# Kernel optimization log

Measured on AMD Instinct MI355X. Metric: run time of the kernel, lower is better.

The kernel has to match this reference:

```python
"""One inference step (DEPTH layers) of a hybrid decoder trunk with Hymba-style parallel head groups.

Each layer has two sub-layers, both adaLN-modulated by a per-sequence conditioning vector c:
  1. mixing sub-layer: RMSNorm -> adaLN shift/scale -> ONE combined input projection whose columns are
     partitioned between a GLA group (gated linear attention, 4 heads, dk=64, dv=128, low-rank rank-16 gate,
     chunked but exactly per-token causal) and a short-conv group (LFM2-style y = B * conv3(C * h), 512 channels),
     outputs concatenated -> ONE output projection -> adaLN gate -> residual add.
  2. channel sub-layer: RMSNorm -> adaLN shift/scale -> squared-ReLU MLP (4*D) -> adaLN gate -> residual add.
A final RMSNorm is applied to the residual stream.

Inputs:
  x_prompt    (BATCH, SEQ, D_MODEL)          new prompt sequences, positions 0..SEQ-1
  x_sample    (DEC_BATCH, DEC_SEQ, D_MODEL)  new tokens of running sequences, positions PAST_LEN..PAST_LEN+DEC_SEQ-1
  state_gla   (DEPTH, DEC_BATCH, GLA_HEADS, GLA_DK, GLA_DV)  GLA recurrent matrix state after PAST_LEN tokens
  state_conv  (DEPTH, DEC_BATCH, CONV_K-1, CONV_CH)           last CONV_K-1 rows of the conv input C*h
  c_prompt    (BATCH, D_MODEL), c_sample (DEC_BATCH, D_MODEL) conditioning vectors
  weights stacked over a leading DEPTH axis, plus final_g (D_MODEL,)
Returns the tuple
  (y_prompt          (BATCH, SEQ, D_MODEL),
   y_sample          (DEC_BATCH, DEC_SEQ, D_MODEL),
   new_gla_prompt    (DEPTH, BATCH, GLA_HEADS, GLA_DK, GLA_DV),
   new_conv_prompt   (DEPTH, BATCH, CONV_K-1, CONV_CH),
   new_gla_sample    (DEPTH, DEC_BATCH, GLA_HEADS, GLA_DK, GLA_DV),
   new_conv_sample   (DEPTH, DEC_BATCH, CONV_K-1, CONV_CH))
"""
import math
import jax, jax.numpy as jnp
from jax import lax
import numpy as np

D_MODEL = 1024
BATCH = 8
SEQ = 2048
DEPTH = 1
DEC_BATCH = 128
DEC_SEQ = 8

MIX_WIDTH = D_MODEL
GLA_WIDTH = MIX_WIDTH // 2
CONV_CH = MIX_WIDTH - GLA_WIDTH
GLA_HEADS = 4
GLA_DV = GLA_WIDTH // GLA_HEADS
GLA_DK = GLA_DV // 2
GLA_KW = GLA_HEADS * GLA_DK
GATE_RANK = 16
GATE_NORM = 16.0
GLA_CHUNK = 16
CONV_K = 3
D_FF = 4 * D_MODEL
N_MOD = 6
EPS = 1e-6
IN_SIZES = (GLA_KW, GLA_KW, GLA_WIDTH, GATE_RANK, GLA_WIDTH, CONV_CH, CONV_CH, CONV_CH)
D_IN_PROJ = 2 * GLA_KW + 2 * GLA_WIDTH + GATE_RANK + 3 * CONV_CH


def rmsnorm(x, g):
    xf = x.astype(jnp.float32)
    y = xf * lax.rsqrt(jnp.mean(xf * xf, axis=-1, keepdims=True) + EPS)
    return (y * g.astype(jnp.float32)).astype(x.dtype)


def gla_recurrence(q, k, v, logd, s0):
    """Exact per-token GLA recurrence S_t = diag(a_t) S_{t-1} + k_t^T v_t, o_t = q_t S_t,
    evaluated in chunks with an intra-chunk causal mask.
    q, k, logd: (b, L, h, dk); v: (b, L, h, dv); s0: (b, h, dk, dv). Returns o (b, L, h, dv), S_final."""
    b, L, h, dk = q.shape
    dv = v.shape[-1]
    c = math.gcd(L, GLA_CHUNK)
    n = L // c

    def blocks(t):
        return t.astype(jnp.float32).reshape(b, n, c, h, t.shape[-1]).transpose(1, 0, 3, 2, 4)

    mask = jnp.tril(jnp.ones((c, c), dtype=bool))

    def step(S, inp):
        qc, kc, vc, gc = inp
        cum = jnp.cumsum(gc, axis=-2)
        last = cum[..., -1:, :]
        q_in = qc * jnp.exp(cum)
        k_in = kc * jnp.exp(-cum)
        k_out = kc * jnp.exp(last - cum)
        att = jnp.where(mask, jnp.einsum('bhtd,bhsd->bhts', q_in, k_in), 0.0)
        o = jnp.einsum('bhts,bhsv->bhtv', att, vc) + jnp.einsum('bhtd,bhdv->bhtv', q_in, S)
        S = jnp.exp(last[..., 0, :])[..., None] * S + jnp.einsum('bhsd,bhsv->bhdv', k_out, vc)
        return S, o

    S, o = lax.scan(step, s0.astype(jnp.float32), (blocks(q), blocks(k), blocks(v), blocks(logd)))
    o = o.transpose(1, 0, 3, 2, 4).reshape(b, L, h, dv)
    return o, S


def mixer(h, gla_state, conv_state, w_in, w_gate_up, b_gate, gla_norm_g, w_conv, w_out):
    b, L, _ = h.shape
    proj = h @ w_in
    idx = np.cumsum(IN_SIZES)[:-1].tolist()
    q, k, v, gz, r, bg, cg, hin = jnp.split(proj, idx, axis=-1)
    logd = jax.nn.log_sigmoid((gz @ w_gate_up + b_gate).astype(jnp.float32)) / GATE_NORM
    q = q.reshape(b, L, GLA_HEADS, GLA_DK) * (GLA_DK ** -0.5)
    k = k.reshape(b, L, GLA_HEADS, GLA_DK)
    v = v.reshape(b, L, GLA_HEADS, GLA_DV)
    logd = logd.reshape(b, L, GLA_HEADS, GLA_DK)
    o, gla_new = gla_recurrence(q, k, v, logd, gla_state)
    o = rmsnorm(o.astype(h.dtype), gla_norm_g.reshape(GLA_HEADS, GLA_DV))
    o = o.reshape(b, L, GLA_WIDTH) * jax.nn.silu(r)
    u = cg * hin
    u_full = jnp.concatenate([conv_state.astype(u.dtype), u], axis=1)
    z = sum(w_conv[j] * u_full[:, j:j + L] for j in range(CONV_K))
    yc = bg * z
    conv_new = u_full[:, -(CONV_K - 1):]
    out = jnp.concatenate([o, yc], axis=-1) @ w_out
    return out, gla_new, conv_new


def layer(x, c, gla_state, conv_state, w_ada, b_ada, norm1_g, w_in, w_gate_up, b_gate, gla_norm_g,
          w_conv, w_out, norm2_g, w_up, w_down):
    mod = (jax.nn.silu(c) @ w_ada + b_ada)[:, None, :]
    sh1, sc1, g1, sh2, sc2, g2 = jnp.split(mod, N_MOD, axis=-1)
    h = rmsnorm(x, norm1_g) * (1 + sc1) + sh1
    m, gla_new, conv_new = mixer(h, gla_state, conv_state, w_in, w_gate_up, b_gate, gla_norm_g, w_conv, w_out)
    x = x + g1 * m
    h = rmsnorm(x, norm2_g) * (1 + sc2) + sh2
    f = jnp.square(jax.nn.relu(h @ w_up)) @ w_down
    x = x + g2 * f
    return x, gla_new, conv_new


def setup_inputs(seed: int = 0) -> dict:
    key = jax.random.key(seed)
    ks = jax.random.split(key, 24)
    nrm = lambda k, s, sc: jax.random.normal(k, s, jnp.float32) * sc
    return {
        "x_prompt": nrm(ks[0], (BATCH, SEQ, D_MODEL), 1.0),
        "x_sample": nrm(ks[1], (DEC_BATCH, DEC_SEQ, D_MODEL), 1.0),
        "state_gla": nrm(ks[2], (DEPTH, DEC_BATCH, GLA_HEADS, GLA_DK, GLA_DV), 0.3),
        "state_conv": nrm(ks[3], (DEPTH, DEC_BATCH, CONV_K - 1, CONV_CH), 1.0),
        "c_prompt": nrm(ks[4], (BATCH, D_MODEL), 1.0),
        "c_sample": nrm(ks[5], (DEC_BATCH, D_MODEL), 1.0),
        "w_ada": nrm(ks[6], (DEPTH, D_MODEL, N_MOD * D_MODEL), 0.5 * D_MODEL ** -0.5),
        "b_ada": nrm(ks[7], (DEPTH, N_MOD * D_MODEL), 0.02),
        "norm1_g": 1.0 + nrm(ks[8], (DEPTH, D_MODEL), 0.02),
        "w_in": nrm(ks[9], (DEPTH, D_MODEL, D_IN_PROJ), D_MODEL ** -0.5),
        "w_gate_up": nrm(ks[10], (DEPTH, GATE_RANK, GLA_KW), GATE_RANK ** -0.5),
        "b_gate": nrm(ks[11], (DEPTH, GLA_KW), 0.02),
        "gla_norm_g": 1.0 + nrm(ks[12], (DEPTH, GLA_WIDTH), 0.02),
        "w_conv": nrm(ks[13], (DEPTH, CONV_K, CONV_CH), CONV_K ** -0.5),
        "w_out": nrm(ks[14], (DEPTH, MIX_WIDTH, D_MODEL), MIX_WIDTH ** -0.5),
        "norm2_g": 1.0 + nrm(ks[15], (DEPTH, D_MODEL), 0.02),
        "w_up": nrm(ks[16], (DEPTH, D_MODEL, D_FF), D_MODEL ** -0.5),
        "w_down": nrm(ks[17], (DEPTH, D_FF, D_MODEL), D_FF ** -0.5),
        "final_g": 1.0 + nrm(ks[18], (D_MODEL,), 0.02),
    }


def reference(x_prompt, x_sample, state_gla, state_conv, c_prompt, c_sample, w_ada, b_ada, norm1_g, w_in,
              w_gate_up, b_gate, gla_norm_g, w_conv, w_out, norm2_g, w_up, w_down, final_g):
    xp, xs = x_prompt, x_sample
    bp = x_prompt.shape[0]
    gla_p, conv_p, gla_s, conv_s = [], [], [], []
    for l in range(DEPTH):
        lw = (w_ada[l], b_ada[l], norm1_g[l], w_in[l], w_gate_up[l], b_gate[l], gla_norm_g[l],
              w_conv[l], w_out[l], norm2_g[l], w_up[l], w_down[l])
        zero_gla = jnp.zeros((bp, GLA_HEADS, GLA_DK, GLA_DV), jnp.float32)
        zero_conv = jnp.zeros((bp, CONV_K - 1, CONV_CH), x_prompt.dtype)
        xp, sg, sc = layer(xp, c_prompt, zero_gla, zero_conv, *lw)
        gla_p.append(sg)
        conv_p.append(sc)
        xs, sg, sc = layer(xs, c_sample, state_gla[l], state_conv[l], *lw)
        gla_s.append(sg)
        conv_s.append(sc)
    y_prompt = rmsnorm(xp, final_g)
    y_sample = rmsnorm(xs, final_g)
    new_gla_prompt = jnp.stack(gla_p)
    new_conv_prompt = jnp.stack(conv_p)
    new_gla_sample = jnp.stack(gla_s)
    new_conv_sample = jnp.stack(conv_s)
    return (y_prompt, y_sample, new_gla_prompt, new_conv_prompt, new_gla_sample, new_conv_sample)
```

## Files before the change

kernel.hip:

```cpp
#include <hip/hip_runtime.h>
#include <hip/hip_cooperative_groups.h>
#include <cstdio>
#include <cstdint>
namespace cg = cooperative_groups;
namespace pg8 {
#define PG8_LAS __attribute__((address_space(3)))
typedef unsigned short bf16_t;
typedef short bf16x8 __attribute__((ext_vector_type(8)));
typedef float f32x4 __attribute__((ext_vector_type(4)));
typedef unsigned u32x4 __attribute__((ext_vector_type(4)));
constexpr int BM = 256, BK = 64, HALF = 128, HTB = HALF * BK * 2  , STAGE_BYTES = 8 * HTB, NXCD = 8, WGM = 8;

__host__ __device__ __forceinline__ int lds_byte(int r, int c) { const int st = (r >> 4) * 2 + (c >> 5), rr = r & 15, cc = c & 31, ob = rr * 64 + cc * 2; return st * 1024 + (ob ^ (((ob >> 9) & 1) << 5)); }
__host__ __device__ __forceinline__ void stage_rc(int b, int& R, int& C) { const int st = b / 1024, sb = b % 1024, swz = sb ^ (((sb >> 9) & 1) << 5); R = (st >> 1) * 16 + swz / 64; C = (st & 1) * 32 + (swz % 64) / 2; }
__host__ __device__ __forceinline__ int perm32(int rho) { const int n = rho >> 4, i = rho & 15; return 8 * (i >> 2) + 4 * n + (i & 3); }

struct Unit { int pm, pn, kof; };
struct Gemm { const bf16_t* A; const bf16_t* Bt; int M, N, K, ld; };

struct StaticOrder {
    int nM, nN, nwg, G, c;
    __host__ __device__ void init(int M, int N, int G_, int c_) { nM = M / BM; nN = N / BM; nwg = nM * nN; G = G_; c = c_; }
    __host__ __device__ bool next(int i, Unit& u) const {
        const long L = (long)i * G + c; if (L >= nwg) return false;
        int wgid = (int)L; { const int q = nwg / NXCD, r = nwg % NXCD, xcd = wgid % NXCD, off = wgid / NXCD; wgid = (xcd < r ? xcd * (q + 1) : r * (q + 1) + (xcd - r) * q) + off; }
        const int nig = WGM * nN, gid = wgid / nig, fm = gid * WGM, gsz = (nM - fm) < WGM ? (nM - fm) : WGM;
        u.pm = fm + ((wgid % nig) % gsz); u.pn = (wgid % nig) / gsz; u.kof = 0; return true;
    }
    __device__ __forceinline__ void a_ready(const Unit&) const {}
    __device__ __forceinline__ void done(const Unit&) const {}
};

struct SplitOrder {
    int pm0, nN, nsplit, kslice, nitems, G, c;
    __host__ __device__ void init(int pm0_, int npm, int nN_, int nsplit_, int kslice_, int G_, int c_) { pm0 = pm0_; nN = nN_; nsplit = nsplit_; kslice = kslice_; nitems = npm * nN_ * nsplit_; G = G_; c = c_; }
    __host__ __device__ bool next(int i, Unit& u) const { const long L = (long)i * G + c; if (L >= nitems) return false; const int l = (int)L, ks = l % nsplit, t = l / nsplit; u.pn = t % nN; u.pm = pm0 + t / nN; u.kof = ks * kslice; return true; }
    __device__ __forceinline__ void a_ready(const Unit&) const {}
    __device__ __forceinline__ void done(const Unit&) const {}
};

__device__ __forceinline__ unsigned cvt_pk_bf16(float lo, float hi) { unsigned r; asm volatile("v_cvt_pk_bf16_f32 %0, %1, %2" : "=v"(r) : "v"(lo), "v"(hi)); return r; }
template <class Epi, class Sched, bool ALIGN_EPI = false, bool SP2 = false>
__device__ __forceinline__ void gemm_phase(PG8_LAS unsigned char* lds, const Gemm g, const Sched& S, const Epi& E) {
    const int tid = threadIdx.x, wid = __builtin_amdgcn_readfirstlane(tid >> 6), lane = tid & 63, wr = wid >> 2, wc = wid & 3, fr = lane & 15, fq = lane >> 4;
    const int K = g.ld, nt = g.K / BK;
    unsigned voffA[2], voffB[2];
#pragma unroll
    for (int i = 0; i < 2; ++i) { int R, C; stage_rc(tid * 16 + i * 8192, R, C); const int Rb = Epi::PERM ? ((R & ~31) + perm32(R & 31)) : R;
        voffA[i] = (unsigned)(R * K + C) * 2u; voffB[i] = (unsigned)(Rb * K + C) * 2u; }
    const size_t kstep = (size_t)(BK * 2);
    const size_t hstep = (size_t)HALF * K * 2;
    const size_t tstep = 2 * hstep;
    const unsigned ldsw = (unsigned)wid * 1024u;
    const int aoff = lds_byte(wr * 64 + fr, fq * 8), boff = lds_byte(wc * 32 + fr, fq * 8);
#define PG8_SA(b, h) (((b) * 2 + (h)) * HTB)
#define PG8_SB(b, h) ((4 + (b) * 2 + (h)) * HTB)
#define PG8_STAGE(bufoff, gbase, voff) do { _Pragma("unroll") for (int _i = 0; _i < 2; ++_i) \
        __builtin_amdgcn_global_load_lds((const unsigned*)((const char*)(gbase) + (voff)[_i]), (PG8_LAS unsigned*)(lds + (bufoff) + ldsw + _i * 8192), 16, 0, 0); } while (0)
#define PG8_LDA(dst, b, h) do { _Pragma("unroll") for (int m = 0; m < 4; ++m) _Pragma("unroll") for (int k = 0; k < 2; ++k) dst[m][k] = *(const PG8_LAS bf16x8*)(lds + PG8_SA(b, h) + aoff + m * 2048 + k * 1024); } while (0)
#define PG8_LDB(dst, b, h) do { _Pragma("unroll") for (int n = 0; n < 2; ++n) _Pragma("unroll") for (int k = 0; k < 2; ++k) dst[n][k] = *(const PG8_LAS bf16x8*)(lds + PG8_SB(b, h) + boff + n * 2048 + k * 1024); } while (0)
#define PG8_MMA(ai, bj, At, Bt) do { __builtin_amdgcn_s_setprio(1); _Pragma("unroll") for (int m = 0; m < 4; ++m) _Pragma("unroll") for (int n = 0; n < 2; ++n) _Pragma("unroll") for (int k = 0; k < 2; ++k) \
        acc[ai][bj][m][n] = __builtin_amdgcn_mfma_f32_16x16x32_bf16(Bt[n][k], At[m][k], acc[ai][bj][m][n], 0, 0, 0); __builtin_amdgcn_s_setprio(0); } while (0)
#define PG8_WAIT_V(n) asm volatile("s_waitcnt vmcnt(" #n ")" ::: "memory")
#define PG8_WAIT_L(n) asm volatile("s_waitcnt lgkmcnt(" #n ")" ::: "memory")
#define PG8_BAR __builtin_amdgcn_s_barrier()
#define PG8_SCHED __builtin_amdgcn_sched_barrier(0)
    Unit cur, nxt; int ui = 0;
    if (!S.next(0, cur)) return;
    f32x4 acc[2][2][4][2];
#pragma unroll
    for (int a = 0; a < 2; ++a)
#pragma unroll
        for (int b = 0; b < 2; ++b)
#pragma unroll
            for (int m = 0; m < 4; ++m)
#pragma unroll
                for (int n = 0; n < 2; ++n) acc[a][b][m][n] = (f32x4){0.f, 0.f, 0.f, 0.f};
    bf16x8 At[4][2], B0[2][2], B1[2][2];
    const char* cA = (const char*)g.A + (size_t)cur.pm * tstep + (size_t)cur.kof * 2; const char* cB = (const char*)g.Bt + (size_t)cur.pn * tstep + (size_t)cur.kof * 2;
    S.a_ready(cur);
    if constexpr (SP2) {
        PG8_STAGE(PG8_SB(0, 0), cB, voffB); PG8_STAGE(PG8_SB(0, 1), cB + hstep, voffB); PG8_STAGE(PG8_SA(0, 0), cA, voffA); PG8_STAGE(PG8_SA(0, 1), cA + hstep, voffA);
        if (wr == 1) PG8_BAR;
        PG8_WAIT_V(2); PG8_BAR;
        PG8_STAGE(PG8_SB(1, 0), cB + kstep, voffB); PG8_STAGE(PG8_SA(1, 0), cA + kstep, voffA); PG8_STAGE(PG8_SB(1, 1), cB + hstep + kstep, voffB);
        PG8_WAIT_V(6); PG8_BAR;
    } else {
        PG8_STAGE(PG8_SB(0, 0), cB, voffB); PG8_STAGE(PG8_SA(0, 0), cA, voffA); PG8_STAGE(PG8_SB(0, 1), cB + hstep, voffB); PG8_STAGE(PG8_SA(0, 1), cA + hstep, voffA);
        if (wr == 1) PG8_BAR;
        PG8_WAIT_V(4); PG8_BAR;
        PG8_STAGE(PG8_SB(1, 0), cB + kstep, voffB); PG8_STAGE(PG8_SA(1, 0), cA + kstep, voffA); PG8_STAGE(PG8_SB(1, 1), cB + hstep + kstep, voffB);
        PG8_WAIT_V(6); PG8_BAR;
    }
    for (;;) {
        const bool has_next = S.next(ui + 1, nxt);
        const char* nA = has_next ? (const char*)g.A + (size_t)nxt.pm * tstep + (size_t)nxt.kof * 2 : cA; const char* nB = has_next ? (const char*)g.Bt + (size_t)nxt.pn * tstep + (size_t)nxt.kof * 2 : cB;
        for (int t = 0; t < nt; t += 2) {
            const bool last = (t == nt - 2);
            const char* a1 = cA + (size_t)(t + 1) * kstep;
            const char* a2 = last ? nA : cA + (size_t)(t + 2) * kstep; const char* b2 = last ? nB : cB + (size_t)(t + 2) * kstep;
            const char* a3 = a2 + kstep; const char* b3 = b2 + kstep;
            if (last && has_next) S.a_ready(nxt);
            if constexpr (SP2) {
            PG8_LDB(B0, 0, 0); PG8_LDB(B1, 0, 1); PG8_SCHED; PG8_LDA(At, 0, 0); PG8_STAGE(PG8_SA(1, 1), a1 + hstep, voffA);
            PG8_WAIT_V(8); PG8_WAIT_L(0); PG8_BAR; PG8_MMA(0, 0, At, B0); PG8_MMA(0, 1, At, B1); PG8_BAR; PG8_SCHED;
            PG8_LDA(At, 0, 1); PG8_STAGE(PG8_SB(0, 0), b2, voffB); PG8_STAGE(PG8_SB(0, 1), b2 + hstep, voffB); PG8_STAGE(PG8_SA(0, 0), a2, voffA);
            PG8_WAIT_V(8); PG8_WAIT_L(0); PG8_BAR; PG8_MMA(1, 0, At, B0); PG8_MMA(1, 1, At, B1); PG8_BAR; PG8_SCHED;
            PG8_LDB(B0, 1, 0); PG8_LDB(B1, 1, 1); PG8_SCHED; PG8_LDA(At, 1, 0); PG8_STAGE(PG8_SA(0, 1), a2 + hstep, voffA);
            PG8_WAIT_V(8); PG8_WAIT_L(0); PG8_BAR; PG8_MMA(0, 0, At, B0); PG8_MMA(0, 1, At, B1); PG8_BAR; PG8_SCHED;
            PG8_LDA(At, 1, 1); PG8_STAGE(PG8_SB(1, 0), b3, voffB); PG8_STAGE(PG8_SB(1, 1), b3 + hstep, voffB); PG8_STAGE(PG8_SA(1, 0), a3, voffA);
            PG8_WAIT_V(8); PG8_WAIT_L(0); PG8_BAR; PG8_MMA(1, 0, At, B0); PG8_MMA(1, 1, At, B1); PG8_BAR; PG8_SCHED;
            } else {
            PG8_LDB(B0, 0, 0); PG8_SCHED; PG8_LDA(At, 0, 0); PG8_STAGE(PG8_SA(1, 1), a1 + hstep, voffA);
            PG8_WAIT_L(8); PG8_BAR; PG8_WAIT_L(0); PG8_MMA(0, 0, At, B0); PG8_BAR; PG8_SCHED;
            PG8_LDB(B1, 0, 1); PG8_STAGE(PG8_SB(0, 0), b2, voffB);
            PG8_BAR; PG8_WAIT_L(0); PG8_MMA(0, 1, At, B1); PG8_BAR;
            PG8_LDA(At, 0, 1); PG8_STAGE(PG8_SA(0, 0), a2, voffA);
            PG8_BAR; PG8_WAIT_L(0); PG8_MMA(1, 0, At, B0); PG8_BAR; PG8_SCHED;
            PG8_STAGE(PG8_SB(0, 1), b2 + hstep, voffB);
            PG8_WAIT_V(6); PG8_BAR; PG8_MMA(1, 1, At, B1); PG8_BAR;
            PG8_LDB(B0, 1, 0); PG8_SCHED; PG8_LDA(At, 1, 0); PG8_STAGE(PG8_SA(0, 1), a2 + hstep, voffA);
            PG8_WAIT_L(8); PG8_BAR; PG8_WAIT_L(0); PG8_MMA(0, 0, At, B0); PG8_BAR; PG8_SCHED;
            PG8_LDB(B1, 1, 1); PG8_STAGE(PG8_SB(1, 0), b3, voffB);
            PG8_BAR; PG8_WAIT_L(0); PG8_MMA(0, 1, At, B1); PG8_BAR;
            PG8_LDA(At, 1, 1); PG8_STAGE(PG8_SA(1, 0), a3, voffA);
            PG8_BAR; PG8_WAIT_L(0); PG8_MMA(1, 0, At, B0); PG8_BAR; PG8_SCHED;
            PG8_STAGE(PG8_SB(1, 1), b3 + hstep, voffB);
            PG8_WAIT_V(6); PG8_BAR; PG8_MMA(1, 1, At, B1); PG8_BAR;
            }
        }
        if constexpr (ALIGN_EPI) { if (wr == 0) PG8_BAR; }
        if constexpr (!Epi::AFTER_DRAIN) { E(acc, cur, wr, wc, fr, fq); S.done(cur); }
        if (!has_next) break;
#pragma unroll
        for (int a = 0; a < 2; ++a)
#pragma unroll
            for (int b = 0; b < 2; ++b)
#pragma unroll
                for (int m = 0; m < 4; ++m)
#pragma unroll
                    for (int n = 0; n < 2; ++n) acc[a][b][m][n] = (f32x4){0.f, 0.f, 0.f, 0.f};
        cur = nxt; cA = nA; cB = nB; ++ui;
        if constexpr (ALIGN_EPI) { if (wr == 1) PG8_BAR; }
    }
    PG8_WAIT_V(0);
    if constexpr (!ALIGN_EPI) { if (wr == 0) PG8_BAR; }
    PG8_BAR;
    if constexpr (Epi::AFTER_DRAIN) { E.fused(acc, cur, wr, wc, fr, fq, lds, wid, lane); S.done(cur); }
#undef PG8_SA
#undef PG8_SB
#undef PG8_STAGE
#undef PG8_LDA
#undef PG8_LDB
#undef PG8_MMA
#undef PG8_WAIT_V
#undef PG8_WAIT_L
#undef PG8_BAR
#undef PG8_SCHED
}
}

#define LAS __attribute__((address_space(3)))
typedef unsigned short bf16_t;
typedef short bf16x8 __attribute__((ext_vector_type(8)));
typedef short bf16x4 __attribute__((ext_vector_type(4)));
typedef float f32x4 __attribute__((ext_vector_type(4)));
typedef unsigned u32x4 __attribute__((ext_vector_type(4)));
typedef unsigned u32x2 __attribute__((ext_vector_type(2)));

constexpr int NTHR = 512, NWAVES = 8;
constexpr int D = 1024, MP = 16384, MS = 1024, M = MP + MS, NBATCH = 136, NIN = 3328, FF = 4096, NMOD = 6144;
constexpr int SEQ = 2048, DSEQ = 8;
constexpr float EPS = 1e-6f;
constexpr size_t HM = 524288;
constexpr size_t WS_MOD = 2 * HM, WS_WIN = 10 * HM, WS_WOUT = 24 * HM, WS_WUP = 28 * HM, WS_WDN = 44 * HM, WS_HB = 60 * HM;
constexpr size_t WS_ACT = 128 * HM;
constexpr size_t WS_Q = 128 * HM, WS_K = 145 * HM, WS_V = 162 * HM, WS_R = 196 * HM, WS_BG = 230 * HM, WS_U = 264 * HM, WS_GZ = 298 * HM;
constexpr size_t WS_KOUT = 302 * HM, WS_VT = 318 * HM, WS_SLOC = 350 * HM, WS_DEC = 414 * HM, WS_SLAB = 416 * HM, WS_END = 480 * HM;
static_assert(WS_ACT + (size_t)M * FF * 2 <= 512 * HM && WS_END <= 512 * HM, "workspace map");
constexpr size_t O_Y = 0, O_NGP = (size_t)M * D, O_NCP = O_NGP + 8 * 4 * 64 * 128, O_NGS = O_NCP + 8 * 2 * 512, O_NCS = O_NGS + (size_t)128 * 4 * 64 * 128;
constexpr int LDS_BYTES = 135168, LDS_CTL_OFF = 131072;

struct Params {
    const float* in[19];
    float* out; unsigned char* ws;
    int ph_lo, ph_hi;
};

__device__ __forceinline__ float bf2f(unsigned short b) { return __uint_as_float(((unsigned)b) << 16); }
__device__ __forceinline__ unsigned pk_bf16(float lo, float hi) { return pg8::cvt_pk_bf16(lo, hi); }
__device__ __forceinline__ float wave_sum(float v) {
#pragma unroll
    for (int o = 1; o < 64; o <<= 1) v += __shfl_xor(v, o);
    return v;
}
__device__ __forceinline__ float silu_f(float x) { return x * __builtin_amdgcn_rcpf(1.0f + __expf(-x)); }
__device__ __forceinline__ float logsigmoid_f(float z) { return fminf(z, 0.f) - __logf(1.0f + __expf(-fabsf(z))); }
__device__ __forceinline__ int batch_of_row(int m) { return m < MP ? (m >> 11) : 8 + ((m - MP) >> 3); }
#define LDS_WAIT() asm volatile("s_waitcnt lgkmcnt(0)" ::: "memory")

struct EpiIn {
    static constexpr bool PERM = true, AFTER_DRAIN = false;
    bf16_t *Q, *K, *V, *R, *BG, *U; float* GZ;
    __device__ __forceinline__ void operator()(const f32x4 (&acc)[2][2][4][2], const pg8::Unit& u, int wr, int wc, int fr, int fq) const {
        const int row0 = u.pm * 256 + wr * 64 + fr, cl = wc * 32 + 8 * fq, pn = u.pn;
        if (pn < 8) {
            bf16_t* base; int ldc, colt; float sc = 1.f; bool act = false;
            if (pn == 0) { base = Q; ldc = 256; colt = 0; sc = 0.125f; }
            else if (pn == 1) { base = K; ldc = 256; colt = 0; }
            else if (pn < 4) { base = V; ldc = 512; colt = (pn - 2) * 256; }
            else if (pn < 6) { base = R; ldc = 512; colt = (pn - 4) * 256; act = true; }
            else { base = BG; ldc = 512; colt = (pn - 6) * 256; }
#pragma unroll
            for (int ai = 0; ai < 2; ++ai)
#pragma unroll
                for (int m = 0; m < 4; ++m) { bf16_t* rowp = base + (size_t)(row0 + ai * 128 + m * 16) * ldc + colt + cl;
#pragma unroll
                    for (int bj = 0; bj < 2; ++bj) { f32x4 v0 = acc[ai][bj][m][0] * sc, v1 = acc[ai][bj][m][1] * sc;
                        if (act) {
#pragma unroll
                            for (int j = 0; j < 4; ++j) { v0[j] = silu_f(v0[j]); v1[j] = silu_f(v1[j]); } }
                        u32x4 w; w.x = pk_bf16(v0[0], v0[1]); w.y = pk_bf16(v0[2], v0[3]); w.z = pk_bf16(v1[0], v1[1]); w.w = pk_bf16(v1[2], v1[3]);
                        *(u32x4*)(rowp + bj * 128) = w; } }
        } else if (pn < 12) {
            const int j0 = (pn - 8) * 128 + cl;
#pragma unroll
            for (int ai = 0; ai < 2; ++ai)
#pragma unroll
                for (int m = 0; m < 4; ++m) { bf16_t* rowp = U + (size_t)(row0 + ai * 128 + m * 16) * 512 + j0;
                    const f32x4 v0 = acc[ai][0][m][0] * acc[ai][1][m][0], v1 = acc[ai][0][m][1] * acc[ai][1][m][1];
                    u32x4 w; w.x = pk_bf16(v0[0], v0[1]); w.y = pk_bf16(v0[2], v0[3]); w.z = pk_bf16(v1[0], v1[1]); w.w = pk_bf16(v1[2], v1[3]);
                    *(u32x4*)rowp = w; }
        } else {
            if (wc == 0 && fq < 2) {
#pragma unroll
                for (int ai = 0; ai < 2; ++ai)
#pragma unroll
                    for (int m = 0; m < 4; ++m) { float* rowp = GZ + (size_t)(row0 + ai * 128 + m * 16) * 16 + 8 * fq;
                        *(f32x4*)rowp = acc[ai][0][m][0]; *(f32x4*)(rowp + 4) = acc[ai][0][m][1]; }
            }
        }
    }
};
struct EpiUp {
    static constexpr bool PERM = true, AFTER_DRAIN = false;
    bf16_t* O;
    __device__ __forceinline__ void operator()(const f32x4 (&acc)[2][2][4][2], const pg8::Unit& u, int wr, int wc, int fr, int fq) const {
        const int row0 = u.pm * 256 + wr * 64 + fr, col0 = u.pn * 256 + wc * 32 + 8 * fq;
#pragma unroll
        for (int ai = 0; ai < 2; ++ai)
#pragma unroll
            for (int m = 0; m < 4; ++m) { bf16_t* rowp = O + (size_t)(row0 + ai * 128 + m * 16) * FF + col0;
#pragma unroll
                for (int bj = 0; bj < 2; ++bj) { f32x4 v0 = acc[ai][bj][m][0], v1 = acc[ai][bj][m][1];
#pragma unroll
                    for (int j = 0; j < 4; ++j) { const float a = fmaxf(v0[j], 0.f), b = fmaxf(v1[j], 0.f); v0[j] = a * a; v1[j] = b * b; }
                    u32x4 w; w.x = pk_bf16(v0[0], v0[1]); w.y = pk_bf16(v0[2], v0[3]); w.z = pk_bf16(v1[0], v1[1]); w.w = pk_bf16(v1[2], v1[3]);
                    *(u32x4*)(rowp + bj * 128) = w; } }
    }
};
template <bool FROM_X> struct EpiRes {
    static constexpr bool PERM = false, AFTER_DRAIN = false;
    const float* xp; const float* xs; float* Y; const float* gate;
    __device__ __forceinline__ void operator()(const f32x4 (&acc)[2][2][4][2], const pg8::Unit& u, int wr, int wc, int fr, int fq) const {
        const int row0 = u.pm * 256 + wr * 64 + fr, col0 = u.pn * 256 + wc * 32 + 4 * fq;
#pragma unroll
        for (int ai = 0; ai < 2; ++ai)
#pragma unroll
            for (int m = 0; m < 4; ++m) { const int row = row0 + ai * 128 + m * 16; const int bi = batch_of_row(row);
                const float* gp = gate + (size_t)bi * NMOD + col0; float* yp = Y + (size_t)row * D + col0;
                const float* bp = FROM_X ? ((row < MP ? xp + (size_t)row * D : xs + (size_t)(row - MP) * D) + col0) : (const float*)yp;
#pragma unroll
                for (int bj = 0; bj < 2; ++bj)
#pragma unroll
                    for (int n = 0; n < 2; ++n) { const int o = bj * 128 + n * 16; const f32x4 g = *(const f32x4*)(gp + o), b = *(const f32x4*)(bp + o);
                        *(f32x4*)(yp + o) = b + g * acc[ai][bj][m][n]; }
                asm volatile("" ::: "memory"); }
    }
};

struct EpiSlab {
    static constexpr bool PERM = false, AFTER_DRAIN = false;
    float* S; int kslice;
    __device__ __forceinline__ void operator()(const f32x4 (&acc)[2][2][4][2], const pg8::Unit& u, int wr, int wc, int fr, int fq) const {
        const int row0 = u.pm * 256 - MP + wr * 64 + fr, col0 = u.pn * 256 + wc * 32 + 4 * fq; float* base = S + (size_t)(u.kof / kslice) * MS * D;
#pragma unroll
        for (int ai = 0; ai < 2; ++ai)
#pragma unroll
            for (int m = 0; m < 4; ++m) { float* yp = base + (size_t)(row0 + ai * 128 + m * 16) * D + col0;
#pragma unroll
                for (int bj = 0; bj < 2; ++bj)
#pragma unroll
                    for (int n = 0; n < 2; ++n) *(f32x4*)(yp + bj * 128 + n * 16) = acc[ai][bj][m][n]; }
    }
};

__device__ __forceinline__ void tr_item(const float* W, int ldn, int Kdim, int k0, int n0src, int nvalid, bf16_t* WT, int n0dst, LAS float* scr, int lane) {
    const int nn = lane & 31;
#pragma unroll 8
    for (int i = 0; i < 32; ++i) { const int kk = 2 * i + (lane >> 5); scr[kk * 33 + nn] = (nn < nvalid) ? W[(size_t)(k0 + kk) * ldn + n0src + nn] : 0.f; }
    LDS_WAIT();
    const int c = lane & 7;
#pragma unroll
    for (int j = 0; j < 4; ++j) { const int n = (lane >> 3) + 8 * j; const LAS float* s = scr + (8 * c) * 33 + n;
        u32x4 o; o.x = pk_bf16(s[0 * 33], s[1 * 33]); o.y = pk_bf16(s[2 * 33], s[3 * 33]); o.z = pk_bf16(s[4 * 33], s[5 * 33]); o.w = pk_bf16(s[6 * 33], s[7 * 33]);
        *(u32x4*)(WT + (size_t)(n0dst + n) * Kdim + k0 + 8 * c) = o; }
    LDS_WAIT();
}
__device__ __forceinline__ void win_map(int vc0, int& src, int& nvalid) {
    nvalid = 32;
    if (vc0 < 1024) src = vc0;
    else if (vc0 < 2048) src = vc0 + 16;
    else if (vc0 < 3072) { const int j = (vc0 - 2048) >> 8, w = (vc0 - 2048) & 255; src = (w < 128) ? (2064 + 128 * j + w) : (2576 + 128 * j + (w - 128)); }
    else { src = 1024 + (vc0 - 3072); nvalid = (vc0 == 3072) ? 16 : 0; if (nvalid == 0) src = 0; }
}
__device__ __forceinline__ void phase_prep(const Params& p, LAS unsigned char* lds, int tid, int wave, int lane) {
    const int G = gridDim.x;
    unsigned char* ws = p.ws;
    {
        LAS float* CS = (LAS float*)lds;
        LAS float* PART = (LAS float*)(lds + 17 * 1024 * 4);
        const float* w_ada = p.in[6]; const float* b_ada = p.in[7]; float* MOD = (float*)(ws + WS_MOD);
        int cur_rg = -1;
        for (int it = blockIdx.x; it < 768; it += G) {
            const int rg = it & 7, cb = it >> 3;
            if (rg != cur_rg) {
                __syncthreads();
                for (int idx = tid; idx < 17 * 1024; idx += NTHR) { const int r = idx >> 10, k = idx & 1023, bi = rg * 17 + r;
                    const float cv = bi < 8 ? p.in[4][bi * 1024 + k] : p.in[5][(bi - 8) * 1024 + k]; CS[idx] = silu_f(cv); }
                cur_rg = rg;
                __syncthreads();
            }
            float acc[17];
#pragma unroll
            for (int r = 0; r < 17; ++r) acc[r] = 0.f;
            const float* wp = w_ada + (size_t)(wave * 128) * NMOD + cb * 64 + lane;
            float wv[2][16];
#pragma unroll
            for (int j = 0; j < 16; ++j) wv[0][j] = wp[(size_t)j * NMOD];
#pragma unroll
            for (int kb = 0; kb < 8; ++kb) {
                if (kb < 7) {
#pragma unroll
                    for (int j = 0; j < 16; ++j) wv[(kb + 1) & 1][j] = wp[(size_t)((kb + 1) * 16 + j) * NMOD]; }
#pragma unroll
                for (int q = 0; q < 4; ++q)
#pragma unroll
                    for (int r = 0; r < 17; ++r) { const f32x4 c4 = *(const LAS f32x4*)(CS + r * 1024 + wave * 128 + kb * 16 + 4 * q);
                        acc[r] += c4[0] * wv[kb & 1][4 * q] + c4[1] * wv[kb & 1][4 * q + 1] + c4[2] * wv[kb & 1][4 * q + 2] + c4[3] * wv[kb & 1][4 * q + 3]; }
            }
#pragma unroll
            for (int r = 0; r < 17; ++r) PART[(wave * 17 + r) * 64 + lane] = acc[r];
            __syncthreads();
            for (int idx = tid; idx < 17 * 64; idx += NTHR) { const int r = idx >> 6, l = idx & 63; float s = b_ada[cb * 64 + l];
#pragma unroll
                for (int w = 0; w < 8; ++w) s += PART[(w * 17 + r) * 64 + l];
                MOD[(size_t)(rg * 17 + r) * NMOD + cb * 64 + l] = s; }
            __syncthreads();
        }
        __syncthreads();
    }
    {
        LAS float* scr = (LAS float*)(lds + wave * 16384);
        const int gw = blockIdx.x * NWAVES + wave, NGW = G * NWAVES;
        constexpr int I_IN = 16 * (NIN / 32), I_OUT = 16 * 32, I_UP = 16 * 128, I_DN = 64 * 32;
        for (int it = gw; it < I_IN + I_OUT + I_UP + I_DN; it += NGW) {
            int r = it;
            if (r < I_IN) { const int nb = r % (NIN / 32), kb = r / (NIN / 32); int src, nv; win_map(nb * 32, src, nv);
                tr_item(p.in[9], 3088, D, kb * 64, src, nv, (bf16_t*)(ws + WS_WIN), nb * 32, scr, lane); continue; } r -= I_IN;
            if (r < I_OUT) { const int nb = r % 32, kb = r / 32; tr_item(p.in[14], D, D, kb * 64, nb * 32, 32, (bf16_t*)(ws + WS_WOUT), nb * 32, scr, lane); continue; } r -= I_OUT;
            if (r < I_UP) { const int nb = r % 128, kb = r / 128; tr_item(p.in[16], FF, D, kb * 64, nb * 32, 32, (bf16_t*)(ws + WS_WUP), nb * 32, scr, lane); continue; } r -= I_UP;
            { const int nb = r % 32, kb = r / 32; tr_item(p.in[17], D, FF, kb * 64, nb * 32, 32, (bf16_t*)(ws + WS_WDN), nb * 32, scr, lane); }
        }
    }
}

__device__ __forceinline__ void norm_mod_vals(const f32x4 (&v)[4], const float* g, const float* sc, const float* sh, bf16_t* orow, int lane) {
    float s = 0.f;
#pragma unroll
    for (int j = 0; j < 4; ++j) s += (v[j][0] * v[j][0] + v[j][1] * v[j][1]) + (v[j][2] * v[j][2] + v[j][3] * v[j][3]);
    const float rstd = 1.0f / sqrtf(wave_sum(s) * (1.f / D) + EPS);
    unsigned long long* o8 = (unsigned long long*)orow + lane;
#pragma unroll
    for (int j = 0; j < 4; ++j) { const f32x4 gg = ((const f32x4*)g)[lane + 64 * j], ss = ((const f32x4*)sc)[lane + 64 * j], hh = ((const f32x4*)sh)[lane + 64 * j];
        const f32x4 y = (v[j] * rstd * gg) * (ss + 1.0f) + hh;
        o8[64 * j] = (unsigned long long)pk_bf16(y[0], y[1]) | ((unsigned long long)pk_bf16(y[2], y[3]) << 32); }
}

template <int NS> __device__ __forceinline__ void slab_row(const float* base, const float* gate, const float* slab, int r, int lane, f32x4 (&v)[4]) {
#pragma unroll
    for (int j = 0; j < 4; ++j) { f32x4 a = ((const f32x4*)(slab + (size_t)r * D))[lane + 64 * j];
#pragma unroll
        for (int ks = 1; ks < NS; ++ks) a += ((const f32x4*)(slab + ((size_t)ks * MS + r) * D))[lane + 64 * j];
        v[j] = ((const f32x4*)base)[lane + 64 * j] + ((const f32x4*)gate)[lane + 64 * j] * a; }
}
__device__ __forceinline__ void gla_decay_item(const Params& p, int it, int lane) {
    unsigned char* ws = p.ws;
    const int b = it >> 7, h = (it >> 5) & 3, c = it & 31, m0 = b * SEQ + c * 64, col = h * 64 + lane;
    const float* GZ = (const float*)(ws + WS_GZ); bf16_t* Q = (bf16_t*)(ws + WS_Q); bf16_t* K = (bf16_t*)(ws + WS_K); bf16_t* KOUT = (bf16_t*)(ws + WS_KOUT);
    float wg[16];
#pragma unroll
    for (int r = 0; r < 16; ++r) wg[r] = p.in[10][r * 256 + col];
    const float bgt = p.in[11][col];
    float last = 0.f;
#pragma unroll 4
    for (int t = 0; t < 64; ++t) {
        const float* gz = GZ + (size_t)(m0 + t) * 16; float z = bgt;
#pragma unroll
        for (int r = 0; r < 16; ++r) z += gz[r] * wg[r];
        last += logsigmoid_f(z) * (1.0f / 16.0f);
    }
    float run = 0.f;
#pragma unroll 1
    for (int tb = 0; tb < 8; ++tb) {
        float ko[8];
#pragma unroll
        for (int j = 0; j < 8; ++j) { const int t = tb * 8 + j; const size_t o = (size_t)(m0 + t) * 256 + col;
            const float* gz = GZ + (size_t)(m0 + t) * 16; float z = bgt;
#pragma unroll
            for (int r = 0; r < 16; ++r) z += gz[r] * wg[r];
            run += logsigmoid_f(z) * (1.0f / 16.0f);
            const float q = bf2f(Q[o]), k = bf2f(K[o]);
            const float qi = q * __expf(run), ki = k * __expf(-run); ko[j] = k * __expf(last - run);
            Q[o] = (bf16_t)(pk_bf16(qi, 0.f) & 0xffffu); K[o] = (bf16_t)(pk_bf16(ki, 0.f) & 0xffffu); }
        u32x4 w; w.x = pk_bf16(ko[0], ko[1]); w.y = pk_bf16(ko[2], ko[3]); w.z = pk_bf16(ko[4], ko[5]); w.w = pk_bf16(ko[6], ko[7]);
        *(u32x4*)(KOUT + ((size_t)it * 64 + lane) * 64 + tb * 8) = w;
    }
    ((float*)(ws + WS_DEC))[(size_t)it * 64 + lane] = __expf(last);
}
__device__ __forceinline__ void gla_vt_item(const Params& p, int it2, int lane) {
    unsigned char* ws = p.ws;
    const int it = it2 >> 1, vh = it2 & 1, b = it >> 7, h = (it >> 5) & 3, c = it & 31, m0 = b * SEQ + c * 64, v = vh * 64 + lane;
    const bf16_t* V = (const bf16_t*)(ws + WS_V) + (size_t)m0 * 512 + h * 128 + v; bf16_t* VT = (bf16_t*)(ws + WS_VT) + ((size_t)it * 128 + v) * 64;
#pragma unroll
    for (int sb = 0; sb < 8; ++sb) { unsigned short e[8];
#pragma unroll
        for (int j = 0; j < 8; ++j) e[j] = V[(size_t)(sb * 8 + j) * 512];
        u32x4 w; w.x = e[0] | ((unsigned)e[1] << 16); w.y = e[2] | ((unsigned)e[3] << 16); w.z = e[4] | ((unsigned)e[5] << 16); w.w = e[6] | ((unsigned)e[7] << 16);
        *(u32x4*)(VT + sb * 8) = w; }
}
__device__ __forceinline__ void gla_sample_item(const Params& p, int its, LAS float* L, int lane) {
    unsigned char* ws = p.ws;
    const int b = its >> 2, h = its & 3, mrow = MP + b * DSEQ;
    const float* GZ = (const float*)(ws + WS_GZ); const bf16_t* Q = (const bf16_t*)(ws + WS_Q); const bf16_t* K = (const bf16_t*)(ws + WS_K);
    const bf16_t* V = (const bf16_t*)(ws + WS_V); const bf16_t* R = (const bf16_t*)(ws + WS_R); bf16_t* HB = (bf16_t*)(ws + WS_HB);
    {
        const int col = h * 64 + lane; float wg[16];
#pragma unroll
        for (int r = 0; r < 16; ++r) wg[r] = p.in[10][r * 256 + col];
        const float bgt = p.in[11][col];
#pragma unroll
        for (int t = 0; t < 8; ++t) { const float* gz = GZ + (size_t)(mrow + t) * 16; float z = bgt;
#pragma unroll
            for (int r = 0; r < 16; ++r) z += gz[r] * wg[r];
            const float ld = logsigmoid_f(z) * (1.0f / 16.0f); const size_t o = (size_t)(mrow + t) * 256 + col;
            L[t * 64 + lane] = __expf(ld); L[512 + t * 64 + lane] = bf2f(K[o]); L[1024 + t * 64 + lane] = bf2f(Q[o]); }
        LDS_WAIT();
    }
    const float* S0p = p.in[2] + (size_t)its * 64 * 128; float* So = p.out + O_NGS + (size_t)its * 64 * 128;
#pragma unroll 1
    for (int hf = 0; hf < 2; ++hf) {
        float s0[64];
#pragma unroll
        for (int d = 0; d < 64; ++d) { const float* sp = S0p + hf * 64 + lane + (d >> 3) * 1024; if ((d & 7) == 0) asm volatile("" : "+v"(sp)); s0[d] = sp[(d & 7) * 128]; }
#pragma unroll 1
        for (int t = 0; t < 8; ++t) {
            const float v0 = bf2f(V[(size_t)(mrow + t) * 512 + h * 128 + hf * 64 + lane]); float o0 = 0.f;
#pragma unroll
            for (int d4 = 0; d4 < 16; ++d4) { const f32x4 a = *(const LAS f32x4*)(L + t * 64 + 4 * d4), k = *(const LAS f32x4*)(L + 512 + t * 64 + 4 * d4), q = *(const LAS f32x4*)(L + 1024 + t * 64 + 4 * d4);
#pragma unroll
                for (int j = 0; j < 4; ++j) { const int d = 4 * d4 + j; s0[d] = a[j] * s0[d] + k[j] * v0; o0 += q[j] * s0[d]; } }
            L[1536 + (hf * 8 + t) * 64 + lane] = o0;
        }
#pragma unroll
        for (int d = 0; d < 64; ++d) { float* sp = So + hf * 64 + lane + (d >> 3) * 1024; if ((d & 7) == 0) asm volatile("" : "+v"(sp)); sp[(d & 7) * 128] = s0[d]; }
    }
    LDS_WAIT();
    const float gn0 = p.in[12][h * 128 + lane], gn1 = p.in[12][h * 128 + 64 + lane];
#pragma unroll 1
    for (int t = 0; t < 8; ++t) {
        const float o0 = L[1536 + t * 64 + lane], o1 = L[1536 + (8 + t) * 64 + lane];
        const float rstd = 1.0f / sqrtf(wave_sum(o0 * o0 + o1 * o1) * (1.f / 128.f) + EPS);
        const size_t vo = (size_t)(mrow + t) * 512 + h * 128 + lane;
        const float r0 = bf2f(R[vo]), r1 = bf2f(R[vo + 64]);
        bf16_t* hp = HB + (size_t)(mrow + t) * D + h * 128 + lane;
        hp[0] = (bf16_t)(pk_bf16(o0 * rstd * gn0 * r0, 0.f) & 0xffffu); hp[64] = (bf16_t)(pk_bf16(o1 * rstd * gn1 * r1, 0.f) & 0xffffu);
    }
    LDS_WAIT();
}
__device__ __forceinline__ void conv_row(const Params& p, int m, int lane) {
    unsigned char* ws = p.ws;
    const bf16_t* U = (const bf16_t*)(ws + WS_U); const bf16_t* BG = (const bf16_t*)(ws + WS_BG); bf16_t* HB = (bf16_t*)(ws + WS_HB);
    const int ch = 8 * lane; const bool prompt = m < MP; const int t = prompt ? (m & (SEQ - 1)) : ((m - MP) & (DSEQ - 1)); const int b = prompt ? (m >> 11) : ((m - MP) >> 3);
    const int L = prompt ? SEQ : DSEQ;
    float u0[8], u1[8], u2[8], bg[8];
    { const u32x4 w = *(const u32x4*)(U + (size_t)m * 512 + ch); const u32x4 g = *(const u32x4*)(BG + (size_t)m * 512 + ch);
#pragma unroll
      for (int j = 0; j < 4; ++j) { u0[2 * j] = __uint_as_float(w[j] << 16); u0[2 * j + 1] = __uint_as_float(w[j] & 0xffff0000u); bg[2 * j] = __uint_as_float(g[j] << 16); bg[2 * j + 1] = __uint_as_float(g[j] & 0xffff0000u); } }
    const float* st = p.in[3] + (size_t)b * 2 * 512 + ch;
    if (t >= 1) { const u32x4 w = *(const u32x4*)(U + (size_t)(m - 1) * 512 + ch);
#pragma unroll
        for (int j = 0; j < 4; ++j) { u1[2 * j] = __uint_as_float(w[j] << 16); u1[2 * j + 1] = __uint_as_float(w[j] & 0xffff0000u); } }
    else {
#pragma unroll
        for (int j = 0; j < 8; ++j) u1[j] = prompt ? 0.f : st[512 + j]; }
    if (t >= 2) { const u32x4 w = *(const u32x4*)(U + (size_t)(m - 2) * 512 + ch);
#pragma unroll
        for (int j = 0; j < 4; ++j) { u2[2 * j] = __uint_as_float(w[j] << 16); u2[2 * j + 1] = __uint_as_float(w[j] & 0xffff0000u); } }
    else {
#pragma unroll
        for (int j = 0; j < 8; ++j) u2[j] = prompt ? 0.f : st[(t == 1 ? 512 : 0) + j]; }
    const float* wc = p.in[13] + ch; float y[8];
#pragma unroll
    for (int j = 0; j < 8; ++j) y[j] = bg[j] * (wc[j] * u2[j] + wc[512 + j] * u1[j] + wc[1024 + j] * u0[j]);
    u32x4 o; o.x = pk_bf16(y[0], y[1]); o.y = pk_bf16(y[2], y[3]); o.z = pk_bf16(y[4], y[5]); o.w = pk_bf16(y[6], y[7]);
    *(u32x4*)(HB + (size_t)m * D + 512 + ch) = o;
    if (t == L - 1) { float* nc = p.out + (prompt ? O_NCP : O_NCS) + (size_t)b * 2 * 512 + ch;
#pragma unroll
        for (int j = 0; j < 8; ++j) { nc[j] = u1[j]; nc[512 + j] = u0[j]; } }
}
__device__ __forceinline__ void gla_sloc_item(const Params& p, int it2, int lane) {
    unsigned char* ws = p.ws;
    const int it = it2 >> 1, vh = it2 & 1, fr = lane & 15, fq = lane >> 4;
    const bf16_t* VT = (const bf16_t*)(ws + WS_VT) + ((size_t)it * 128 + vh * 64) * 64; const bf16_t* KO = (const bf16_t*)(ws + WS_KOUT) + (size_t)it * 64 * 64;
    f32x4 acc[4][4];
#pragma unroll
    for (int a = 0; a < 4; ++a)
#pragma unroll
        for (int b = 0; b < 4; ++b) acc[a][b] = (f32x4){0.f, 0.f, 0.f, 0.f};
#pragma unroll
    for (int ks = 0; ks < 2; ++ks) { bf16x8 A[4], B[4];
#pragma unroll
        for (int i = 0; i < 4; ++i) { A[i] = *(const bf16x8*)(VT + (size_t)(16 * i + fr) * 64 + 32 * ks + 8 * fq); B[i] = *(const bf16x8*)(KO + (size_t)(16 * i + fr) * 64 + 32 * ks + 8 * fq); }
#pragma unroll
        for (int a = 0; a < 4; ++a)
#pragma unroll
            for (int b = 0; b < 4; ++b) acc[a][b] = __builtin_amdgcn_mfma_f32_16x16x32_bf16(A[a], B[b], acc[a][b], 0, 0, 0); }
    float* SL = (float*)(ws + WS_SLOC) + ((size_t)it * 128 + vh * 64) * 64;
#pragma unroll
    for (int a = 0; a < 4; ++a)
#pragma unroll
        for (int b = 0; b < 4; ++b)
#pragma unroll
            for (int i = 0; i < 4; ++i) SL[(size_t)(16 * a + 4 * fq + i) * 64 + 16 * b + fr] = acc[a][b][i];
}
__device__ __forceinline__ void gla_scan(const Params& p, int tid) {
    unsigned char* ws = p.ws;
    f32x4* SL = (f32x4*)(ws + WS_SLOC); const f32x4* DEC = (const f32x4*)(ws + WS_DEC);
    for (int idx = blockIdx.x * NTHR + tid; idx < 32 * 128 * 16; idx += gridDim.x * NTHR) {
        const int bh = idx >> 11, v = (idx >> 4) & 127, d4 = idx & 15;
        f32x4 S = (f32x4){0.f, 0.f, 0.f, 0.f};
#pragma unroll 8
        for (int c = 0; c < 32; ++c) { const size_t o = ((size_t)(bh * 32 + c) * 128 + v) * 16 + d4; const f32x4 t = SL[o], dc = DEC[(size_t)(bh * 32 + c) * 16 + d4]; SL[o] = S; S = dc * S + t; }
        float* ng = p.out + O_NGP + (size_t)bh * 64 * 128 + v;
#pragma unroll
        for (int i = 0; i < 4; ++i) ng[(size_t)(4 * d4 + i) * 128] = S[i];
    }
}
__device__ __forceinline__ void gla_out_item(const Params& p, int it2, int lane) {
    unsigned char* ws = p.ws;
    const int it = it2 >> 1, th = it2 & 1, fr = lane & 15, fq = lane >> 4;
    const int b = it >> 7, h = (it >> 5) & 3, c = it & 31, m0 = b * SEQ + c * 64;
    const bf16_t* Q = (const bf16_t*)(ws + WS_Q) + (size_t)m0 * 256 + h * 64; const bf16_t* K = (const bf16_t*)(ws + WS_K) + (size_t)m0 * 256 + h * 64;
    const bf16_t* VT = (const bf16_t*)(ws + WS_VT) + (size_t)it * 128 * 64; const float* ST = (const float*)(ws + WS_SLOC) + (size_t)it * 128 * 64;
    bf16x8 Bq[2][2];
#pragma unroll
    for (int tt = 0; tt < 2; ++tt)
#pragma unroll
        for (int ks = 0; ks < 2; ++ks) Bq[tt][ks] = *(const bf16x8*)(Q + (size_t)(32 * th + 16 * tt + fr) * 256 + 32 * ks + 8 * fq);
    u32x2 P[4][2];
#pragma unroll
    for (int st = 0; st < 4; ++st) {
        if (st < 2 + 2 * th) {
            f32x4 a0 = (f32x4){0.f, 0.f, 0.f, 0.f}, a1 = a0;
#pragma unroll
            for (int ks = 0; ks < 2; ++ks) { const bf16x8 Ak = *(const bf16x8*)(K + (size_t)(16 * st + fr) * 256 + 32 * ks + 8 * fq);
                a0 = __builtin_amdgcn_mfma_f32_16x16x32_bf16(Ak, Bq[0][ks], a0, 0, 0, 0); a1 = __builtin_amdgcn_mfma_f32_16x16x32_bf16(Ak, Bq[1][ks], a1, 0, 0, 0); }
            const int t0 = 32 * th + fr, t1 = t0 + 16;
#pragma unroll
            for (int i = 0; i < 4; ++i) { const int s = 16 * st + 4 * fq + i; a0[i] = (s <= t0) ? a0[i] : 0.f; a1[i] = (s <= t1) ? a1[i] : 0.f; }
            P[st][0].x = pk_bf16(a0[0], a0[1]); P[st][0].y = pk_bf16(a0[2], a0[3]); P[st][1].x = pk_bf16(a1[0], a1[1]); P[st][1].y = pk_bf16(a1[2], a1[3]);
        } else { P[st][0] = (u32x2){0u, 0u}; P[st][1] = (u32x2){0u, 0u}; }
    }
    f32x4 acc[8][2];
#pragma unroll
    for (int vt = 0; vt < 8; ++vt) { acc[vt][0] = (f32x4){0.f, 0.f, 0.f, 0.f}; acc[vt][1] = acc[vt][0]; }
#pragma unroll
    for (int kp = 0; kp < 2; ++kp) {
        if (kp < 1 + th) {
            bf16x8 Bp[2];
#pragma unroll
            for (int tt = 0; tt < 2; ++tt) { u32x4 w; w.x = P[2 * kp][tt].x; w.y = P[2 * kp][tt].y; w.z = P[2 * kp + 1][tt].x; w.w = P[2 * kp + 1][tt].y; Bp[tt] = __builtin_bit_cast(bf16x8, w); }
#pragma unroll
            for (int vt = 0; vt < 8; ++vt) { const bf16_t* vp = VT + (size_t)(16 * vt + fr) * 64 + 32 * kp + 4 * fq;
                const u32x2 lo = *(const u32x2*)vp, hi = *(const u32x2*)(vp + 16); u32x4 w; w.x = lo.x; w.y = lo.y; w.z = hi.x; w.w = hi.y; const bf16x8 Av = __builtin_bit_cast(bf16x8, w);
                acc[vt][0] = __builtin_amdgcn_mfma_f32_16x16x32_bf16(Av, Bp[0], acc[vt][0], 0, 0, 0); acc[vt][1] = __builtin_amdgcn_mfma_f32_16x16x32_bf16(Av, Bp[1], acc[vt][1], 0, 0, 0); }
        }
    }
#pragma unroll
    for (int ks = 0; ks < 2; ++ks)
#pragma unroll
        for (int vt = 0; vt < 8; ++vt) { const float* sp = ST + (size_t)(16 * vt + fr) * 64 + 32 * ks + 8 * fq; const f32x4 s0 = *(const f32x4*)sp, s1 = *(const f32x4*)(sp + 4);
            u32x4 w; w.x = pk_bf16(s0[0], s0[1]); w.y = pk_bf16(s0[2], s0[3]); w.z = pk_bf16(s1[0], s1[1]); w.w = pk_bf16(s1[2], s1[3]); const bf16x8 As = __builtin_bit_cast(bf16x8, w);
            acc[vt][0] = __builtin_amdgcn_mfma_f32_16x16x32_bf16(As, Bq[0][ks], acc[vt][0], 0, 0, 0); acc[vt][1] = __builtin_amdgcn_mfma_f32_16x16x32_bf16(As, Bq[1][ks], acc[vt][1], 0, 0, 0); }
    const bf16_t* R = (const bf16_t*)(ws + WS_R); bf16_t* HB = (bf16_t*)(ws + WS_HB); const float* gn = p.in[12] + h * 128;
#pragma unroll
    for (int tt = 0; tt < 2; ++tt) { float ss = 0.f;
#pragma unroll
        for (int vt = 0; vt < 8; ++vt) ss += (acc[vt][tt][0] * acc[vt][tt][0] + acc[vt][tt][1] * acc[vt][tt][1]) + (acc[vt][tt][2] * acc[vt][tt][2] + acc[vt][tt][3] * acc[vt][tt][3]);
        ss += __shfl_xor(ss, 16); ss += __shfl_xor(ss, 32);
        const float rstd = 1.0f / sqrtf(ss * (1.f / 128.f) + EPS);
        const int mrow = m0 + 32 * th + 16 * tt + fr;
#pragma unroll
        for (int vt = 0; vt < 8; ++vt) { const int v = 16 * vt + 4 * fq; const f32x4 g4 = *(const f32x4*)(gn + v); const u32x2 rw = *(const u32x2*)(R + (size_t)mrow * 512 + h * 128 + v);
            const float r0 = __uint_as_float(rw.x << 16), r1 = __uint_as_float(rw.x & 0xffff0000u), r2 = __uint_as_float(rw.y << 16), r3 = __uint_as_float(rw.y & 0xffff0000u);
            const f32x4 o = acc[vt][tt] * rstd * g4;
            u32x2 w; w.x = pk_bf16(o[0] * r0, o[1] * r1); w.y = pk_bf16(o[2] * r2, o[3] * r3);
            *(u32x2*)(HB + (size_t)mrow * D + h * 128 + v) = w; }
    }
}

#define RLX_AGENT __ATOMIC_RELAXED, __HIP_MEMORY_SCOPE_AGENT
#define XB_TMO      128
#define XB_XCNT(j)  (256  + 64 * (j))
#define XB_XSUB(j)  (1280 + 64 * (j))
#define XB_XGEN(j)  (2304 + 64 * (j))
#define XB_TOP      3328
#define XB_TOPGEN   3392
#define XCD_BAR_WORDS 3456
#define XB_SPIN_CAP (1u << 18)

__device__ __forceinline__ unsigned xb_ld(unsigned* p)              { return __hip_atomic_load(p, __ATOMIC_RELAXED, __HIP_MEMORY_SCOPE_AGENT); }
__device__ __forceinline__ unsigned xb_add(unsigned* p, unsigned v) { return __hip_atomic_fetch_add(p, v, __ATOMIC_RELAXED, __HIP_MEMORY_SCOPE_AGENT); }
__device__ __forceinline__ unsigned xb_xcc_id() { return (unsigned)__builtin_amdgcn_s_getreg((3 << 11) | 20) & 0xFu; }
#define XB_SPIN(cond, bar) do { unsigned _sp = 0; while (cond) { __builtin_amdgcn_s_sleep(1); \
    if ((++_sp & 255u) == 0u) { if (xb_ld(&(bar)[XB_TMO])) break; if (_sp > XB_SPIN_CAP) { atomicAdd(&(bar)[XB_TMO], 1u); break; } } } } while (0)

struct XcdBarrier {
    unsigned* bar; unsigned x;
    volatile LAS unsigned* st;
};

__device__ __forceinline__ XcdBarrier xcd_barrier_post(unsigned* bar, volatile LAS unsigned* st) {
    XcdBarrier b; b.bar = bar; b.x = xb_xcc_id(); b.st = st;
    if (threadIdx.x == 0) (void)xb_add(&bar[XB_XCNT(b.x)], 1u);
    return b;
}
__device__ __forceinline__ void xcd_barrier_complete(unsigned* bar, unsigned x, unsigned& nloc, unsigned& nx) {
    const unsigned G = gridDim.x * gridDim.y * gridDim.z;
    unsigned sum, cnt, mine, sp = 0u;
    for (;;) {
        sum = 0u; cnt = 0u; mine = 0u;
#pragma unroll
        for (unsigned j = 0; j < 16; ++j) { const unsigned c = xb_ld(&bar[XB_XCNT(j)]); sum += c; cnt += (c > 0u) ? 1u : 0u; mine = (j == x) ? c : mine; }
        if (sum == G) break;
        __builtin_amdgcn_s_sleep(1);
        if ((++sp & 255u) == 0u) { if (xb_ld(&bar[XB_TMO])) break; if (sp > XB_SPIN_CAP) { atomicAdd(&bar[XB_TMO], 1u); break; } }
    }
    nloc = mine > 0u ? mine : 1u; nx = cnt > 0u ? cnt : 1u;
}

// ... 166 lines not shown
```

Baseline: 861.0 us.

## Compute adaLN modulation GEMV with bf16 MFMA instead of scalar FMAs

The adaLN modulation projection (silu(c) times w_ada for all 136 conditioning rows) is rewritten. It used to be a scalar FP32 dot-product loop over row groups. Now each block owns a 32-column slice, stages silu(c) as bf16 in LDS, and uses 16x16x32 bf16 MFMA across a K-split over waves, followed by an LDS reduction. This reduces the per-column-block redundant c loading and the scalar FMA work. In exchange, the modulation weights and activations are rounded to bf16, which lowers precision.

```diff
diff --git a/kernel.hip b/kernel.hip
--- a/kernel.hip
+++ b/kernel.hip
@@ -318,45 +318,53 @@
     const int G = gridDim.x;
     unsigned char* ws = p.ws;
     {
-        LAS float* CS = (LAS float*)lds;
-        LAS float* PART = (LAS float*)(lds + 17 * 1024 * 4);
         const float* w_ada = p.in[6]; const float* b_ada = p.in[7]; float* MOD = (float*)(ws + WS_MOD);
-        int cur_rg = -1;
-        for (int it = blockIdx.x; it < 768; it += G) {
-            const int rg = it & 7, cb = it >> 3;
-            if (rg != cur_rg) {
+        const int fr = lane & 15, fq = lane >> 4, ct = wave & 1, kq = wave >> 1;
+        for (int it = blockIdx.x; it < 192; it += G) {
+            const int n0 = it * 32;
+            f32x4 acc[9];
+#pragma unroll
+            for (int rt = 0; rt < 9; ++rt) acc[rt] = (f32x4){0.f, 0.f, 0.f, 0.f};
+#pragma unroll 1
+            for (int kc = 0; kc < 4; ++kc) {
+                float wreg[2][8];
+#pragma unroll
+                for (int s = 0; s < 2; ++s) { const float* wp = w_ada + (size_t)(256 * kc + 32 * (2 * kq + s) + 8 * fq) * NMOD + n0 + 16 * ct + fr;
+#pragma unroll
+                    for (int j = 0; j < 8; ++j) wreg[s][j] = wp[(size_t)j * NMOD]; }
                 __syncthreads();
-                for (int idx = tid; idx < 17 * 1024; idx += NTHR) { const int r = idx >> 10, k = idx & 1023, bi = rg * 17 + r;
-                    const float cv = bi < 8 ? p.in[4][bi * 1024 + k] : p.in[5][(bi - 8) * 1024 + k]; CS[idx] = silu_f(cv); }
-                cur_rg = rg;
+                for (int idx = tid; idx < 144 * 64; idx += NTHR) { const int r = idx >> 6, k4 = (idx & 63) * 4; f32x4 cv = (f32x4){0.f, 0.f, 0.f, 0.f};
+                    if (r < NBATCH) cv = *(const f32x4*)((r < 8 ? p.in[4] + (size_t)r * D : p.in[5] + (size_t)(r - 8) * D) + 256 * kc + k4);
+                    u32x2 w; w.x = pk_bf16(silu_f(cv[0]), silu_f(cv[1])); w.y = pk_bf16(silu_f(cv[2]), silu_f(cv[3]));
+                    *(LAS u32x2*)(lds + r * 528 + k4 * 2) = w; }
                 __syncthreads();
+#pragma unroll
+                for (int s = 0; s < 2; ++s) {
+                    float w8[8];
+#pragma unroll
+                    for (int j = 0; j < 8; ++j) w8[j] = wreg[s][j];
+                    u32x4 bw; bw.x = pk_bf16(w8[0], w8[1]); bw.y = pk_bf16(w8[2], w8[3]); bw.z = pk_bf16(w8[4], w8[5]); bw.w = pk_bf16(w8[6], w8[7]);
+                    const bf16x8 Bf = __builtin_bit_cast(bf16x8, bw);
+#pragma unroll
+                    for (int rt = 0; rt < 9; ++rt) { const bf16x8 Af = *(const LAS bf16x8*)(lds + (16 * rt + fr) * 528 + (32 * (2 * kq + s) + 8 * fq) * 2);
+                        acc[rt] = __builtin_amdgcn_mfma_f32_16x16x32_bf16(Af, Bf, acc[rt], 0, 0, 0); }
+                }
             }
-            float acc[17];
-#pragma unroll
-            for (int r = 0; r < 17; ++r) acc[r] = 0.f;
-            const float* wp = w_ada + (size_t)(wave * 128) * NMOD + cb * 64 + lane;
-            float wv[2][16];
-#pragma unroll
-            for (int j = 0; j < 16; ++j) wv[0][j] = wp[(size_t)j * NMOD];
-#pragma unroll
-            for (int kb = 0; kb < 8; ++kb) {
-                if (kb < 7) {
-#pragma unroll
-                    for (int j = 0; j < 16; ++j) wv[(kb + 1) & 1][j] = wp[(size_t)((kb + 1) * 16 + j) * NMOD]; }
-#pragma unroll
-                for (int q = 0; q < 4; ++q)
-#pragma unroll
-                    for (int r = 0; r < 17; ++r) { const f32x4 c4 = *(const LAS f32x4*)(CS + r * 1024 + wave * 128 + kb * 16 + 4 * q);
-                        acc[r] += c4[0] * wv[kb & 1][4 * q] + c4[1] * wv[kb & 1][4 * q + 1] + c4[2] * wv[kb & 1][4 * q + 2] + c4[3] * wv[kb & 1][4 * q + 3]; }
-            }
-#pragma unroll
-            for (int r = 0; r < 17; ++r) PART[(wave * 17 + r) * 64 + lane] = acc[r];
             __syncthreads();
-            for (int idx = tid; idx < 17 * 64; idx += NTHR) { const int r = idx >> 6, l = idx & 63; float s = b_ada[cb * 64 + l];
-#pragma unroll
-                for (int w = 0; w < 8; ++w) s += PART[(w * 17 + r) * 64 + l];
-                MOD[(size_t)(rg * 17 + r) * NMOD + cb * 64 + l] = s; }
+            LAS float* RED = (LAS float*)lds;
+#pragma unroll
+            for (int rt = 0; rt < 9; ++rt)
+#pragma unroll
+                for (int i = 0; i < 4; ++i) RED[((wave * 9 + rt) * 4 + i) * 64 + lane] = acc[rt][i];
             __syncthreads();
+#pragma unroll
+            for (int e = 0; e < 3; ++e) { const int rt = kq + 4 * e;
+                if (rt < 9) {
+#pragma unroll
+                    for (int i = 0; i < 4; ++i) { const int row = 16 * rt + 4 * fq + i; float s = 0.f;
+#pragma unroll
+                        for (int q = 0; q < 4; ++q) s += RED[(((q * 2 + ct) * 9 + rt) * 4 + i) * 64 + lane];
+                        if (row < NBATCH) MOD[(size_t)row * NMOD + n0 + 16 * ct + fr] = s + b_ada[n0 + 16 * ct + fr]; } } }
         }
         __syncthreads();
     }
```

Result: faster. 821.4 us (-4.6%).
